# Kernel optimization log

Measured on AMD Instinct MI355X. Metric: run time of the kernel, lower is better.

The kernel has to match this reference:

```python
import jax, jax.numpy as jnp
from jax import lax

D_MODEL = 1024
BATCH = 1
SEQ = 16384
DEPTH = 2
DEC_BATCH = 128
DEC_SEQ = 4
PAST_LEN = 16384

N_MIXERS = 2
N_ATTN_LAYERS = (DEPTH + 1) // 2
N_GLA_LAYERS = DEPTH // 2
HEAD_DIM = 64
N_Q_HEADS = D_MODEL // HEAD_DIM
N_KV_HEADS = 4
GROUP = N_Q_HEADS // N_KV_HEADS
WINDOW = 128
ATTN_BLOCK = 128
GLA_HEADS = 4
GLA_DK = (D_MODEL // 2) // GLA_HEADS
GLA_DV = D_MODEL // GLA_HEADS
GLA_GATE_RANK = 16
GLA_TAU = 16.0
GLA_CHUNK = 64
D_FF = 4 * D_MODEL
ALPHA = (2.0 * DEPTH) ** 0.25
BETA = (8.0 * DEPTH) ** -0.25
LN_EPS = 1e-5


F32 = jnp.float32


def _layernorm(x, g, b):
    xf = x.astype(F32)
    mu = jnp.mean(xf, axis=-1, keepdims=True)
    var = jnp.mean(jnp.square(xf - mu), axis=-1, keepdims=True)
    return ((xf - mu) * lax.rsqrt(var + LN_EPS) * g.astype(F32) + b.astype(F32)).astype(x.dtype)


def _adaln(c, w_mod, b_mod):
    mod = jax.nn.silu(c) @ w_mod + b_mod
    shift, scale, gate = jnp.split(mod, 3, axis=-1)
    return shift[:, None, :], scale[:, None, :], gate[:, None, :]


def _alibi_slopes():
    h = jnp.arange(1, N_Q_HEADS + 1, dtype=F32)
    return jnp.exp2(-8.0 * h / N_Q_HEADS).reshape(N_KV_HEADS, GROUP)


def _attend(q, k, v, qpos, kpos, sinks):
    s = jnp.einsum('bntkgd,bnskd->bnkgts', q, k).astype(F32) * (HEAD_DIM ** -0.5)
    dist = qpos[:, :, None] - kpos[:, None, :]
    valid = (dist >= 0) & (dist <= WINDOW) & (kpos[:, None, :] >= 0)
    slopes = _alibi_slopes()
    s = s - slopes[:, :, None, None] * dist[None, :, None, None].astype(F32)
    s = jnp.where(valid[None, :, None, None], s, -jnp.inf)
    sink = jnp.broadcast_to(sinks.astype(F32).reshape(N_KV_HEADS, GROUP, 1, 1), s.shape[:-1] + (1,))
    p = jax.nn.softmax(jnp.concatenate([s, sink], axis=-1), axis=-1)[..., :-1]
    return jnp.einsum('bnkgts,bnskd->bntkgd', p.astype(v.dtype), v)


def _attn_mixer(h, w_in, w_out, sinks, cache_k, cache_v, pos0):
    B, L, _ = h.shape
    qkv = h @ w_in
    nq, nkv = N_Q_HEADS * HEAD_DIM, N_KV_HEADS * HEAD_DIM
    q, k, v = jnp.split(qkv, [nq, nq + nkv], axis=-1)
    q = q.reshape(B, L, N_KV_HEADS, GROUP, HEAD_DIM)
    k = k.reshape(B, L, N_KV_HEADS, HEAD_DIM)
    v = v.reshape(B, L, N_KV_HEADS, HEAD_DIM)
    if cache_k is None:
        nb = L // ATTN_BLOCK
        qb = q.reshape(B, nb, ATTN_BLOCK, N_KV_HEADS, GROUP, HEAD_DIM)
        kb = k.reshape(B, nb, ATTN_BLOCK, N_KV_HEADS, HEAD_DIM)
        vb = v.reshape(B, nb, ATTN_BLOCK, N_KV_HEADS, HEAD_DIM)
        padw = ((0, 0), (1, 0), (0, 0), (0, 0), (0, 0))
        kk = jnp.concatenate([jnp.pad(kb, padw)[:, :-1], kb], axis=2)
        vv = jnp.concatenate([jnp.pad(vb, padw)[:, :-1], vb], axis=2)
        qpos = pos0 + jnp.arange(L, dtype=jnp.int32).reshape(nb, ATTN_BLOCK)
        kpos = jnp.concatenate([qpos - ATTN_BLOCK, qpos], axis=1)
        o = _attend(qb, kk, vv, qpos, kpos, sinks)
        w = min(WINDOW, L)
        new_k, new_v = k[:, L - w:], v[:, L - w:]
    else:
        W = cache_k.shape[1]
        kk = jnp.concatenate([cache_k.astype(k.dtype), k], axis=1)
        vv = jnp.concatenate([cache_v.astype(v.dtype), v], axis=1)
        qpos = (pos0 + jnp.arange(L, dtype=jnp.int32))[None]
        kpos = (pos0 - W + jnp.arange(W + L, dtype=jnp.int32))[None]
        o = _attend(q[:, None], kk[:, None], vv[:, None], qpos, kpos, sinks)
        new_k, new_v = kk[:, L:], vv[:, L:]
    o = o.reshape(B, L, nq) @ w_out
    return o, new_k, new_v


def _gla_chunked(q, k, v, lg, S0):
    B, L, H, dk = q.shape
    C = min(GLA_CHUNK, L)
    pad = (-L) % C
    n = (L + pad) // C

    def blk(a):
        a = jnp.pad(a.astype(F32), ((0, 0), (0, pad), (0, 0), (0, 0)))
        return a.reshape(B, n, C, H, a.shape[-1])

    q, k, v, lg = blk(q), blk(k), blk(v), blk(lg)
    b = jnp.cumsum(lg, axis=2)
    qd = q * jnp.exp(b)
    kd = k * jnp.exp(-b)
    causal = jnp.tril(jnp.ones((C, C), dtype=bool))
    A = jnp.where(causal, jnp.einsum('bnthk,bnshk->bnhts', qd, kd), 0.0)
    o_intra = jnp.einsum('bnhts,bnshv->bnthv', A, v)
    bC = b[:, :, -1]
    kdec = k * jnp.exp(bC[:, :, None] - b)

    def step(S, inp):
        qd_c, kdec_c, v_c, bC_c = inp
        o_c = jnp.einsum('bthk,bhkv->bthv', qd_c, S)
        S = jnp.exp(bC_c)[..., None] * S + jnp.einsum('bthk,bthv->bhkv', kdec_c, v_c)
        return S, o_c

    S, o_inter = lax.scan(step, S0.astype(F32),
                          (jnp.moveaxis(qd, 1, 0), jnp.moveaxis(kdec, 1, 0),
                           jnp.moveaxis(v, 1, 0), jnp.moveaxis(bC, 1, 0)))
    o = o_intra + jnp.moveaxis(o_inter, 0, 1)
    return o.reshape(B, n * C, H, -1)[:, :L], S


def _gla_mixer(h, w_in, w_gate_up, b_gate, norm_g, w_out, S0):
    B, L, _ = h.shape
    nk, nv = GLA_HEADS * GLA_DK, GLA_HEADS * GLA_DV
    proj = h @ w_in
    q, k, v, r, gdown = jnp.split(proj, [nk, 2 * nk, 2 * nk + nv, 2 * nk + 2 * nv], axis=-1)
    lg = jax.nn.log_sigmoid((gdown @ w_gate_up + b_gate).astype(F32)) / GLA_TAU
    q = q.reshape(B, L, GLA_HEADS, GLA_DK) * (GLA_DK ** -0.5)
    k = k.reshape(B, L, GLA_HEADS, GLA_DK)
    v = v.reshape(B, L, GLA_HEADS, GLA_DV)
    lg = lg.reshape(B, L, GLA_HEADS, GLA_DK)
    if S0 is None:
        S0 = jnp.zeros((B, GLA_HEADS, GLA_DK, GLA_DV), F32)
    o, S = _gla_chunked(q, k, v, lg, S0)
    o = o * lax.rsqrt(jnp.mean(jnp.square(o), axis=-1, keepdims=True) + LN_EPS) * norm_g.astype(F32)
    o = o.reshape(B, L, nv) * jax.nn.silu(r.astype(F32))
    return o.astype(h.dtype) @ w_out, S


def _mlp(h, w1, w2):
    return jnp.square(jax.nn.relu(h @ w1)) @ w2


def _trunk(x, c, caches_k, caches_v, states, pos0, w_mod, b_mod, ln_g, ln_b,
           attn_w_in, attn_w_out, attn_sinks, gla_w_in, gla_w_gate_up, gla_b_gate,
           gla_norm_g, gla_w_out, mlp_w1, mlp_w2):
    new_k, new_v, new_s = [], [], []
    for i in range(DEPTH):
        j = i // N_MIXERS
        shift, scale, gate = _adaln(c, w_mod[i, 0], b_mod[i, 0])
        h = x * (1.0 + scale) + shift
        if i % N_MIXERS == 0:
            ck = None if caches_k is None else caches_k[j]
            cv = None if caches_v is None else caches_v[j]
            out, kn, vn = _attn_mixer(h, attn_w_in[j], attn_w_out[j], attn_sinks[j], ck, cv, pos0)
            new_k.append(kn)
            new_v.append(vn)
        else:
            s0 = None if states is None else states[j]
            out, sn = _gla_mixer(h, gla_w_in[j], gla_w_gate_up[j], gla_b_gate[j],
                                 gla_norm_g[j], gla_w_out[j], s0)
            new_s.append(sn)
        x = _layernorm(ALPHA * x + gate * out, ln_g[i, 0], ln_b[i, 0])
        shift, scale, gate = _adaln(c, w_mod[i, 1], b_mod[i, 1])
        out = _mlp(x * (1.0 + scale) + shift, mlp_w1[i], mlp_w2[i])
        x = _layernorm(ALPHA * x + gate * out, ln_g[i, 1], ln_b[i, 1])
    return x, jnp.stack(new_k), jnp.stack(new_v), jnp.stack(new_s)


def setup_inputs(seed: int = 0) -> dict:
    key = jax.random.key(seed)
    ks = jax.random.split(key, 24)
    nrm = jax.random.normal
    win = min(WINDOW, PAST_LEN)
    nq, nkv = N_Q_HEADS * HEAD_DIM, N_KV_HEADS * HEAD_DIM
    nk, nv = GLA_HEADS * GLA_DK, GLA_HEADS * GLA_DV
    attn_cols = nq + 2 * nkv
    gla_cols = 2 * nk + 2 * nv + GLA_GATE_RANK
    attn_col_scale = jnp.concatenate([jnp.ones((nq + nkv,), F32), jnp.full((nkv,), BETA, F32)])
    gla_col_scale = jnp.concatenate([jnp.ones((2 * nk,), F32), jnp.full((nv,), BETA, F32),
                                     jnp.ones((nv + GLA_GATE_RANK,), F32)])
    return {
        "x_prompt": nrm(ks[0], (BATCH, SEQ, D_MODEL), F32),
        "x_sample": nrm(ks[1], (DEC_BATCH, DEC_SEQ, D_MODEL), F32),
        "cache_k": nrm(ks[2], (N_ATTN_LAYERS, DEC_BATCH, win, N_KV_HEADS, HEAD_DIM), F32),
        "cache_v": nrm(ks[3], (N_ATTN_LAYERS, DEC_BATCH, win, N_KV_HEADS, HEAD_DIM), F32),
        "state_gla": nrm(ks[4], (N_GLA_LAYERS, DEC_BATCH, GLA_HEADS, GLA_DK, GLA_DV), F32),
        "c_prompt": nrm(ks[5], (BATCH, D_MODEL), F32),
        "c_sample": nrm(ks[6], (DEC_BATCH, D_MODEL), F32),
        "w_mod": nrm(ks[7], (DEPTH, 2, D_MODEL, 3 * D_MODEL), F32) * D_MODEL ** -0.5,
        "b_mod": nrm(ks[8], (DEPTH, 2, 3 * D_MODEL), F32) * 0.02,
        "ln_g": 1.0 + 0.02 * nrm(ks[9], (DEPTH, 2, D_MODEL), F32),
        "ln_b": 0.02 * nrm(ks[10], (DEPTH, 2, D_MODEL), F32),
        "attn_w_in": nrm(ks[11], (N_ATTN_LAYERS, D_MODEL, attn_cols), F32) * D_MODEL ** -0.5 * attn_col_scale,
        "attn_w_out": nrm(ks[12], (N_ATTN_LAYERS, nq, D_MODEL), F32) * nq ** -0.5 * BETA,
        "attn_sinks": nrm(ks[13], (N_ATTN_LAYERS, N_Q_HEADS), F32),
        "gla_w_in": nrm(ks[14], (N_GLA_LAYERS, D_MODEL, gla_cols), F32) * D_MODEL ** -0.5 * gla_col_scale,
        "gla_w_gate_up": nrm(ks[15], (N_GLA_LAYERS, GLA_GATE_RANK, nk), F32) * GLA_GATE_RANK ** -0.5,
        "gla_b_gate": 0.1 * nrm(ks[16], (N_GLA_LAYERS, nk), F32),
        "gla_norm_g": 1.0 + 0.02 * nrm(ks[17], (N_GLA_LAYERS, GLA_DV), F32),
        "gla_w_out": nrm(ks[18], (N_GLA_LAYERS, nv, D_MODEL), F32) * nv ** -0.5 * BETA,
        "mlp_w1": nrm(ks[19], (DEPTH, D_MODEL, D_FF), F32) * D_MODEL ** -0.5,
        "mlp_w2": nrm(ks[20], (DEPTH, D_FF, D_MODEL), F32) * D_FF ** -0.5 * BETA,
    }


def reference(x_prompt, x_sample, cache_k, cache_v, state_gla, c_prompt, c_sample,
              w_mod, b_mod, ln_g, ln_b, attn_w_in, attn_w_out, attn_sinks,
              gla_w_in, gla_w_gate_up, gla_b_gate, gla_norm_g, gla_w_out, mlp_w1, mlp_w2):
    y_prompt, k_p, v_p, s_p = _trunk(
        x_prompt, c_prompt, None, None, None, 0, w_mod, b_mod, ln_g, ln_b,
        attn_w_in, attn_w_out, attn_sinks, gla_w_in, gla_w_gate_up, gla_b_gate,
        gla_norm_g, gla_w_out, mlp_w1, mlp_w2)
    y_sample, k_s, v_s, s_s = _trunk(
        x_sample, c_sample, cache_k, cache_v, state_gla, PAST_LEN, w_mod, b_mod, ln_g, ln_b,
        attn_w_in, attn_w_out, attn_sinks, gla_w_in, gla_w_gate_up, gla_b_gate,
        gla_norm_g, gla_w_out, mlp_w1, mlp_w2)
    return (y_prompt, y_sample, k_p, v_p, s_p, k_s, v_s, s_s)
```

## Files before the change

kernel.hip:

```cpp
#include <hip/hip_runtime.h>
#include <hip/hip_cooperative_groups.h>
#include <cstdio>
#include <cstdint>
namespace cg = cooperative_groups;

#define LAS __attribute__((address_space(3)))
typedef unsigned short bf16_t;
typedef short bf16x8 __attribute__((ext_vector_type(8)));
typedef float f32x4 __attribute__((ext_vector_type(4)));
typedef unsigned u32x4 __attribute__((ext_vector_type(4)));
typedef unsigned u32x2 __attribute__((ext_vector_type(2)));

constexpr int D = 1024, LP = 16384, NSEQ = 128, LS = 4, RS = NSEQ * LS, R = LP + RS;
constexpr int CPAD = 256, MODN = 12288;
constexpr int NQKV = 1536, GLAN = 3088, GLANP = 3328, DFF = 4096;
constexpr float ALPHA = 1.4142135623730951f;
constexpr float LN_EPS = 1e-5f;
constexpr int NPH = 19;
constexpr int LDS_BYTES = 131072 + 1024;

constexpr size_t O_Y = 0, O_KP = 17301504, O_VP = 17334272, O_GP = 17367040, O_KS = 17498112, O_VS = 21692416, O_GS = 25886720;
constexpr size_t WS_WT_AIN = 0;
constexpr size_t WS_WT_AOUT = WS_WT_AIN + (size_t)NQKV * D * 2;
constexpr size_t WS_WT_GIN = WS_WT_AOUT + (size_t)D * D * 2;
// ... 342 lines not shown
    const float* g = p.in[9] + lnidx * D; const float* b = p.in[10] + lnidx * D;
#define COLK(k) ((((k) >> 1) * 512) + lane * 8 + ((k) & 1) * 4)
    f32x4 gv[4], bv[4];
#pragma unroll
    for (int k = 0; k < 4; ++k) { gv[k] = *(const f32x4*)(g + COLK(k)); bv[k] = *(const f32x4*)(b + COLK(k)); }
    f32x4 gm[4], bm[4];
#pragma unroll
    for (int k = 0; k < 4; ++k) { gm[k] = gv[k]; bm[k] = bv[k];
        if (nset >= 0) { const f32x4 sh = *(const f32x4*)(mod + nset * 3072 + COLK(k)), sc = *(const f32x4*)(mod + nset * 3072 + 1024 + COLK(k)) + 1.f;
            gm[k] = gv[k] * sc; bm[k] = bv[k] * sc + sh; } }
    const int rstep = nwg * 8;
    u32x4 nv[2];
    { const int row0 = wg * 8 + wave;
      nv[0] = *(const u32x4*)(Yb + (size_t)row0 * D + lane * 8); nv[1] = *(const u32x4*)(Yb + (size_t)row0 * D + 512 + lane * 8); }
    for (int row = wg * 8 + wave; row < R; row += rstep) {
        float* yr = Y + (size_t)row * D;
        f32x4 v[4]; float s = 0.f;
        if (row < LP) {
#pragma unroll
            for (int k2 = 0; k2 < 2; ++k2) { v[2 * k2] = (f32x4){bflo(nv[k2][0]), bfhi(nv[k2][0]), bflo(nv[k2][1]), bfhi(nv[k2][1])};
                v[2 * k2 + 1] = (f32x4){bflo(nv[k2][2]), bfhi(nv[k2][2]), bflo(nv[k2][3]), bfhi(nv[k2][3])}; }
            if (row + rstep < LP) { nv[0] = *(const u32x4*)(Yb + (size_t)(row + rstep) * D + lane * 8); nv[1] = *(const u32x4*)(Yb + (size_t)(row + rstep) * D + 512 + lane * 8); }
        } else {
            const float* pr = (const float*)(p.ws + WS_PART) + (size_t)(row - LP) * D;
            const float* gr = mod + (size_t)crow_of(row) * MODN + gset * 3072 + 2048;
            float mu0 = 0.f, rs0 = 1.f;
            if (lnidx > 0) { const float2 st = *(const float2*)(stats + 2 * (size_t)row); mu0 = st.x; rs0 = st.y; }
#pragma unroll
            for (int k = 0; k < 4; ++k) { const int col = COLK(k);
                f32x4 a = *(const f32x4*)(pr + col);
#pragma unroll 3
                for (int sp = 1; sp < nsplit; ++sp) a = a + *(const f32x4*)(pr + (size_t)sp * RS * D + col);
                f32x4 x;
                if (lnidx == 0) x = *(const f32x4*)(p.in[1] + (size_t)(row - LP) * D + col);
                else x = (*(const f32x4*)(yr + col) - mu0) * rs0 * *(const f32x4*)(g - D + col) + *(const f32x4*)(b - D + col);
                v[k] = x * ALPHA + *(const f32x4*)(gr + col) * a;
                if (nset >= 0) *(f32x4*)(yr + col) = v[k]; }
        }
#pragma unroll
        for (int k = 0; k < 4; ++k) s += v[k][0] + v[k][1] + v[k][2] + v[k][3];
        const float mu = wave_sum(s) * (1.f / D);
        float q = 0.f;
#pragma unroll
        for (int k = 0; k < 4; ++k) { const f32x4 d = v[k] - mu; q += d[0] * d[0] + d[1] * d[1] + d[2] * d[2] + d[3] * d[3]; }
        const float rstd = rsqrtf(wave_sum(q) * (1.f / D) + LN_EPS);
        if (nset >= 0 && lane == 0) *(float2*)(stats + 2 * (size_t)row) = make_float2(mu, rstd);
        const float* mr = mod + (size_t)crow_of(row) * MODN + (nset >= 0 ? nset * 3072 : 0);
        if (nset < 0) {
#pragma unroll
            for (int k = 0; k < 4; ++k) *(f32x4*)(yr + COLK(k)) = (v[k] - mu) * rstd * gv[k] + bv[k];
        } else {
            f32x4 h[4];
#pragma unroll
            for (int k = 0; k < 4; ++k) { const int col = COLK(k);
                if (row < LP) h[k] = (v[k] - mu) * rstd * gm[k] + bm[k];
                else { const f32x4 x = (v[k] - mu) * rstd * gv[k] + bv[k]; const f32x4 sh = *(const f32x4*)(mr + col), sc = *(const f32x4*)(mr + 1024 + col); h[k] = x * (sc + 1.f) + sh; } }
#pragma unroll
            for (int k2 = 0; k2 < 2; ++k2) { u32x4 o; o[0] = cvt_pk_bf16(h[2 * k2][0], h[2 * k2][1]); o[1] = cvt_pk_bf16(h[2 * k2][2], h[2 * k2][3]);
                o[2] = cvt_pk_bf16(h[2 * k2 + 1][0], h[2 * k2 + 1][1]); o[3] = cvt_pk_bf16(h[2 * k2 + 1][2], h[2 * k2 + 1][3]);
                *(u32x4*)(H + (size_t)row * D + k2 * 512 + lane * 8) = o; }
        }
    }
#undef COLK
}

__device__ __forceinline__ void attn_prompt_unit(const Params& p, unsigned char* shm, int unit) {
    const int tid = tidx(), lane = tid & 63, w = tid >> 6, c = lane & 15, q = lane >> 4;
    const int nb = unit >> 2, hk = unit & 3;
    const bf16_t* QKV = (const bf16_t*)(p.ws + WS_BIG);
    bf16_t* O = (bf16_t*)(p.ws + WS_H);
    bf16_t* Ks = (bf16_t*)shm;
    bf16_t* Vs = (bf16_t*)(shm + 36864);
    const int rbase = nb * 128 - 128;
#pragma unroll
    for (int i = 0; i < 4; ++i) { const int ch = tid + i * 512, s = ch >> 3, cc = ch & 7; const int grow = rbase + s;
        u32x4 v = (u32x4){0u, 0u, 0u, 0u};
        if (grow >= 0) v = *(const u32x4*)(QKV + (size_t)grow * NQKV + 1024 + hk * 64 + cc * 8);
        *(u32x4*)(Ks + s * 72 + cc * 8) = v; }
#pragma unroll
    for (int i = 0; i < 4; ++i) { const int ch = tid + i * 512, sr = ch >> 3, cc = ch & 7; const int grow = rbase + sr;
        u32x4 v = (u32x4){0u, 0u, 0u, 0u};
        if (grow >= 0) v = *(const u32x4*)(QKV + (size_t)grow * NQKV + 1280 + hk * 64 + cc * 8);
        *(u32x4*)(Vs + sr * 72 + cc * 8) = v; }
    if (nb == 127) {
        float* ok = p.out + O_KP; float* ov = p.out + O_VP;
        for (int idx = tid; idx < 128 * 64; idx += 512) { const int s = idx >> 6, d = idx & 63; const size_t row = (size_t)(LP - 128 + s);
            ok[(s * 4 + hk) * 64 + d] = bf2f(QKV[row * NQKV + 1024 + hk * 64 + d]);
            ov[(s * 4 + hk) * 64 + d] = bf2f(QKV[row * NQKV + 1280 + hk * 64 + d]); }
    }
    __syncthreads();
    bf16x8 qn[2];
#pragma unroll
    for (int kk = 0; kk < 2; ++kk) qn[kk] = *(const bf16x8*)(QKV + (size_t)(nb * 128 + (w & 3) * 32 + c) * NQKV + (hk * 4 + (w >> 2)) * 64 + kk * 32 + q * 8);
#pragma unroll 1
    for (int it = 0; it < 4; ++it) {
        const int task = w + 8 * (it >> 1), tt = it & 1;
        const int hq = hk * 4 + (task >> 2), w0 = (task & 3) * 32;
        const float slope = exp2f(-0.5f * (float)(hq + 1));
        const float sink = p.in[13][hq];
        bf16x8 qf[2];
#pragma unroll
        for (int kk = 0; kk < 2; ++kk) qf[kk] = qn[kk];
        { const int it2 = it < 3 ? it + 1 : 3, task2 = w + 8 * (it2 >> 1), tt2 = it2 & 1, hq2 = hk * 4 + (task2 >> 2), w02 = (task2 & 3) * 32;
#pragma unroll
          for (int kk = 0; kk < 2; ++kk) qn[kk] = *(const bf16x8*)(QKV + (size_t)(nb * 128 + w02 + tt2 * 16 + c) * NQKV + hq2 * 64 + kk * 32 + q * 8); }
        f32x4 sc[10];
#pragma unroll
        for (int st = 0; st < 10; ++st) {
            sc[st] = (f32x4){0.f, 0.f, 0.f, 0.f};
#pragma unroll
            for (int kk = 0; kk < 2; ++kk) {
                const bf16x8 kf = *(const bf16x8*)(Ks + (w0 + st * 16 + c) * 72 + kk * 32 + q * 8);
                sc[st] = __builtin_amdgcn_mfma_f32_16x16x32_bf16(kf, qf[kk], sc[st], 0, 0, 0);
            }
        }
        float mx = sink;
        const int tq = w0 + tt * 16 + c;
#pragma unroll
        for (int st = 0; st < 10; ++st)
#pragma unroll
            for (int e = 0; e < 4; ++e) {
                const int s = w0 + st * 16 + q * 4 + e, dist = tq + 128 - s;
                const bool valid = dist >= 0 && dist <= 128 && (nb > 0 || s >= 128);
                const float v = valid ? sc[st][e] * 0.125f - slope * (float)dist : -INFINITY;
                sc[st][e] = v; mx = fmaxf(mx, v);
            }
        mx = fmaxf(mx, __shfl_xor(mx, 16, 64)); mx = fmaxf(mx, __shfl_xor(mx, 32, 64));
        float ssum = 0.f;
#pragma unroll
        for (int st = 0; st < 10; ++st)
#pragma unroll
            for (int e = 0; e < 4; ++e) { const float pv = __expf(sc[st][e] - mx); sc[st][e] = pv; ssum += pv; }
        ssum += __shfl_xor(ssum, 16, 64); ssum += __shfl_xor(ssum, 32, 64);
        const float linv = 1.f / (ssum + __expf(sink - mx));
        f32x4 o[4];
#pragma unroll
        for (int dt = 0; dt < 4; ++dt) o[dt] = (f32x4){0.f, 0.f, 0.f, 0.f};
#pragma unroll
        for (int pp = 0; pp < 5; ++pp) {
            u32x4 pu; pu[0] = cvt_pk_bf16(sc[2 * pp][0], sc[2 * pp][1]); pu[1] = cvt_pk_bf16(sc[2 * pp][2], sc[2 * pp][3]);
            pu[2] = cvt_pk_bf16(sc[2 * pp + 1][0], sc[2 * pp + 1][1]); pu[3] = cvt_pk_bf16(sc[2 * pp + 1][2], sc[2 * pp + 1][3]);
            const bf16x8 pf = __builtin_bit_cast(bf16x8, pu);
#pragma unroll
            for (int dt = 0; dt < 4; ++dt) {
                const bf16_t* vp = Vs + (w0 + 32 * pp + 4 * q + (c >> 2)) * 72 + dt * 16 + 4 * (c & 3);
                const bf16x8 vf = tr_pair(vp, vp + 16 * 72);
                o[dt] = __builtin_amdgcn_mfma_f32_16x16x32_bf16(vf, pf, o[dt], 0, 0, 0);
            }
        }
#pragma unroll
        for (int dt = 0; dt < 4; ++dt) {
            const f32x4 v = o[dt] * linv;
            u32x2 u; u[0] = cvt_pk_bf16(v[0], v[1]); u[1] = cvt_pk_bf16(v[2], v[3]);
            *(u32x2*)(O + (size_t)(nb * 128 + w0 + tt * 16 + c) * D + hq * 64 + dt * 16 + q * 4) = u;
        }
    }
    __syncthreads();
}

__device__ __forceinline__ void attn_sample_unit(const Params& p, unsigned char* shm, int unit) {
    const int tid = tidx(), lane = tid & 63, w = tid >> 6;
    const int b = unit >> 2, hk = unit & 3;
    const bf16_t* QKV = (const bf16_t*)(p.ws + WS_BIG);
    bf16_t* O = (bf16_t*)(p.ws + WS_H);
    float* Kf = (float*)shm;
    float* Vf = Kf + 132 * 65;
    float* Qf = Vf + 132 * 65;
    float* P = Qf + 16 * 64;
    const float* ck = p.in[2]; const float* cv = p.in[3];
    float* ok = p.out + O_KS; float* ov = p.out + O_VS;
    { f32x4 kq[4], vq[4];
#pragma unroll
      for (int e = 0; e < 4; ++e) { const int ch = tid + e * 512, j = ch >> 4, c4 = (ch & 15) * 4; const size_t src = ((size_t)(b * 128 + j) * 4 + hk) * 64 + c4;
          kq[e] = *(const f32x4*)(ck + src); vq[e] = *(const f32x4*)(cv + src); }
#pragma unroll
      for (int e = 0; e < 4; ++e) { const int ch = tid + e * 512, j = ch >> 4, c4 = (ch & 15) * 4;
#pragma unroll
          for (int x = 0; x < 4; ++x) { Kf[j * 65 + c4 + x] = kq[e][x]; Vf[j * 65 + c4 + x] = vq[e][x]; }
          if (j >= 4) { const size_t dst = ((size_t)(b * 128 + j - 4) * 4 + hk) * 64 + c4; *(f32x4*)(ok + dst) = kq[e]; *(f32x4*)(ov + dst) = vq[e]; } } }
    if (tid < 256) { const int t = tid >> 6, d = tid & 63; const size_t row = (size_t)(LP + b * 4 + t);
        const float kv = bf2f(QKV[row * NQKV + 1024 + hk * 64 + d]), vv = bf2f(QKV[row * NQKV + 1280 + hk * 64 + d]);
        Kf[(128 + t) * 65 + d] = kv; Vf[(128 + t) * 65 + d] = vv;
        const size_t dst = ((size_t)(b * 128 + 124 + t) * 4 + hk) * 64 + d; ok[dst] = kv; ov[dst] = vv; }
    for (int idx = tid; idx < 16 * 64; idx += 512) { const int row = idx >> 6, d = idx & 63, g = row >> 2, t = row & 3;
        Qf[idx] = bf2f(QKV[(size_t)(LP + b * 4 + t) * NQKV + (hk * 4 + g) * 64 + d]); }
    __syncthreads();
    for (int idx = tid; idx < 16 * 132; idx += 512) { const int row = idx / 132, j = idx - row * 132, g = row >> 2, t = row & 3;
        const int dist = t + 128 - j;
        float v = -INFINITY;
        if (dist >= 0 && dist <= 128) {
            float a = 0.f;
#pragma unroll 16
            for (int d = 0; d < 64; ++d) a += Qf[row * 64 + d] * Kf[j * 65 + d];
            v = a * 0.125f - exp2f(-0.5f * (float)(hk * 4 + g + 1)) * (float)dist; }
        P[row * 136 + j] = v; }
    __syncthreads();
#pragma unroll
    for (int rr = 0; rr < 2; ++rr) { const int row = w * 2 + rr, g = row >> 2;
        const float sink = p.in[13][hk * 4 + g];
        float v0 = P[row * 136 + lane], v1 = P[row * 136 + 64 + lane], v2 = lane < 4 ? P[row * 136 + 128 + lane] : -INFINITY;
        const float m = fmaxf(wave_max(fmaxf(fmaxf(v0, v1), v2)), sink);
        v0 = __expf(v0 - m); v1 = __expf(v1 - m); v2 = __expf(v2 - m);
        const float inv = 1.f / (wave_sum(v0 + v1 + v2) + __expf(sink - m));
        P[row * 136 + lane] = v0 * inv; P[row * 136 + 64 + lane] = v1 * inv; if (lane < 4) P[row * 136 + 128 + lane] = v2 * inv; }
    __syncthreads();
#pragma unroll
    for (int rr = 0; rr < 2; ++rr) { const int idx = tid + rr * 512, row = idx >> 6, d = idx & 63, g = row >> 2, t = row & 3;
        float a = 0.f;
        for (int j = 0; j < 132; ++j) a += P[row * 136 + j] * Vf[j * 65 + d];
        O[(size_t)(LP + b * 4 + t) * D + (hk * 4 + g) * 64 + d] = (bf16_t)(cvt_pk_bf16(a, 0.f) & 0xffffu); }
    __syncthreads();
}

constexpr int G_QD = 0;
constexpr int G_KD = 17408;
constexpr int G_KDT = 34816;
constexpr int G_VT = 53248;
constexpr int G_AM = 90112;
constexpr int G_GD = 99328;
constexpr int G_EBC = 103424;
constexpr int G_SEG = 103936;
constexpr int G_RED = 105984;

__device__ __forceinline__ float log_sigmoid(float z) { return fminf(z, 0.f) - __logf(1.f + __expf(-fabsf(z))); }

template <bool FULL>
__device__ __forceinline__ float gla_preamble(const bf16_t* PROJ, unsigned char* shm, int r0, int h, const float (&wup)[16], float bg) {
    const int tid = tidx();
    bf16_t* QD = (bf16_t*)(shm + G_QD); bf16_t* KD = (bf16_t*)(shm + G_KD); bf16_t* KDT = (bf16_t*)(shm + G_KDT); bf16_t* VT = (bf16_t*)(shm + G_VT);
    float* GD = (float*)(shm + G_GD); float* EBC = (float*)(shm + G_EBC); float* SEG = (float*)(shm + G_SEG);
#pragma unroll
    for (int e = 0; e < 2; ++e) { const int idx = tid + e * 512, t = idx >> 4, j = idx & 15; GD[idx] = bf2f(PROJ[(size_t)(r0 + t) * GLANP + 3072 + j]); }
    const int i = tid & 127, seg = tid >> 7;
    unsigned short kraw[16], qraw[16];
#pragma unroll
    for (int tt = 0; tt < 16; ++tt) { const size_t rr = (size_t)(r0 + seg * 16 + tt) * GLANP + h * 128 + i; kraw[tt] = PROJ[rr + 512]; if (FULL) qraw[tt] = PROJ[rr]; }
#pragma unroll
    for (int e = 0; e < 4; ++e) { const int ch = tid + e * 512, t = ch >> 5, cc = ch & 31;
        *(u32x4*)(VT + t * 264 + cc * 8) = *(const u32x4*)(PROJ + (size_t)(r0 + t) * GLANP + 1024 + h * 256 + cc * 8); }
    __syncthreads();
    float bl[16]; float run = 0.f;
#pragma unroll
    for (int tt = 0; tt < 16; ++tt) { const int t = seg * 16 + tt; float z = bg;
#pragma unroll
        for (int j = 0; j < 16; ++j) z += GD[t * 16 + j] * wup[j];
        run += log_sigmoid(z) * (1.f / 16.f); bl[tt] = run; }
    SEG[seg * 128 + i] = run;
    __syncthreads();
    float pre = 0.f, tot = 0.f;
#pragma unroll
    for (int s = 0; s < 4; ++s) { const float v = SEG[s * 128 + i]; tot += v; if (s < seg) pre += v; }
    float kdv[16];
#pragma unroll
    for (int tt = 0; tt < 16; ++tt) { const int t = seg * 16 + tt; const float bt = pre + bl[tt];
        const float kv = bf2f(kraw[tt]);
        kdv[tt] = kv * __expf(tot - bt);
        if (FULL) {
            const float qv = bf2f(qraw[tt]) * 0.08838834764831845f;
            QD[t * 136 + i] = (bf16_t)(cvt_pk_bf16(qv * __expf(bt), 0.f) & 0xffffu);
            KD[t * 136 + i] = (bf16_t)(cvt_pk_bf16(kv * __expf(-bt), 0.f) & 0xffffu);
        } }
    { u32x4 v0, v1;
      v0[0] = cvt_pk_bf16(kdv[0], kdv[1]); v0[1] = cvt_pk_bf16(kdv[2], kdv[3]); v0[2] = cvt_pk_bf16(kdv[4], kdv[5]); v0[3] = cvt_pk_bf16(kdv[6], kdv[7]);
      v1[0] = cvt_pk_bf16(kdv[8], kdv[9]); v1[1] = cvt_pk_bf16(kdv[10], kdv[11]); v1[2] = cvt_pk_bf16(kdv[12], kdv[13]); v1[3] = cvt_pk_bf16(kdv[14], kdv[15]);
      *(u32x4*)(KDT + i * 72 + seg * 16) = v0; *(u32x4*)(KDT + i * 72 + seg * 16 + 8) = v1; }
    if (seg == 0) EBC[i] = __expf(tot);
    __syncthreads();
    return tot;
}

__device__ __forceinline__ void gla_state_update(f32x4 (&S)[8][2], unsigned char* shm, int w, int c, int q) {
    const bf16_t* KDT = (const bf16_t*)(shm + G_KDT); const bf16_t* VT = (const bf16_t*)(shm + G_VT); const float* EBC = (const float*)(shm + G_EBC);
#pragma unroll
    for (int ib = 0; ib < 8; ++ib) { const f32x4 eb = *(const f32x4*)(EBC + ib * 16 + q * 4); S[ib][0] = S[ib][0] * eb; S[ib][1] = S[ib][1] * eb; }
#pragma unroll
    for (int kk = 0; kk < 2; ++kk) {
        bf16x8 vf[2];
#pragma unroll
        for (int jb = 0; jb < 2; ++jb) { const bf16_t* vp = VT + (kk * 32 + 8 * q + (c >> 2)) * 264 + w * 32 + jb * 16 + 4 * (c & 3); vf[jb] = tr_pair(vp, vp + 4 * 264); }
#pragma unroll
        for (int ib = 0; ib < 8; ++ib) { const bf16x8 kf = *(const bf16x8*)(KDT + (ib * 16 + c) * 72 + kk * 32 + q * 8);
            S[ib][0] = __builtin_amdgcn_mfma_f32_16x16x32_bf16(kf, vf[0], S[ib][0], 0, 0, 0);
            S[ib][1] = __builtin_amdgcn_mfma_f32_16x16x32_bf16(kf, vf[1], S[ib][1], 0, 0, 0); }
    }
}

__device__ __forceinline__ void gla_g1_item(const Params& p, unsigned char* shm, int item) {
    const int tid = tidx(), lane = tid & 63, w = tid >> 6, c = lane & 15, q = lane >> 4;
    const int sc = item >> 2, h = item & 3;
    const bf16_t* PROJ = (const bf16_t*)(p.ws + WS_BIG);
    float* GST = (float*)(p.ws + WS_GST); float* GDEC = (float*)(p.ws + WS_GDEC);
    float wup[16]; const int i = tid & 127;
#pragma unroll
// ... 222 lines not shown
__device__ __forceinline__ void xcd_barrier(const XcdBarrier& b) {
    asm volatile("s_waitcnt vmcnt(0)" ::: "memory");
    __syncthreads();
    if (threadIdx.x == 0) {
        unsigned* bar = b.bar;
        __builtin_amdgcn_s_waitcnt(0);
        unsigned nloc = b.st[0], nx = b.st[1];
        if (nloc == 0u) { xcd_barrier_complete(bar, b.x, nloc, nx); b.st[0] = nloc; b.st[1] = nx; }
        const unsigned old = xb_add(&bar[XB_XSUB(b.x)], 1u);
        const unsigned gen = old / nloc;
        if (old + 1u == (gen + 1u) * nloc) {
            __builtin_amdgcn_fence(__ATOMIC_RELEASE, "agent");
            asm volatile("s_waitcnt vmcnt(0)" ::: "memory");
            const unsigned og = xb_add(&bar[XB_TOP], 1u);
            const unsigned tg = og / nx;
            if (og + 1u == (tg + 1u) * nx) xb_add(&bar[XB_TOPGEN], 1u);
            else XB_SPIN(xb_ld(&bar[XB_TOPGEN]) == tg, bar);
            __builtin_amdgcn_fence(__ATOMIC_ACQUIRE, "agent");
            xb_add(&bar[XB_XGEN(b.x)], 1u);
            asm volatile("s_waitcnt vmcnt(0)" ::: "memory");
        } else {
            XB_SPIN(xb_ld(&bar[XB_XGEN(b.x)]) == gen, bar);
            __builtin_amdgcn_fence(__ATOMIC_ACQUIRE, "agent");
            asm volatile("s_waitcnt vmcnt(0)" ::: "memory");
        }
    }
    __syncthreads();
}

#ifndef USE_XB
#define USE_XB 1
#endif
#ifndef REP_MASK
#define REP_MASK 0u
#endif
#ifndef EXTRA_SYNCS
#define EXTRA_SYNCS 0
#endif
#ifndef PROBE_LN
#define PROBE_LN 0
#endif
#ifndef PROBE_GS
#define PROBE_GS 0
#endif
#ifndef PROBE_W2
#define PROBE_W2 0
#endif
#ifndef ONLY_PH
#define ONLY_PH -1
#endif
#define PHSEL(n) (ONLY_PH < 0 || ONLY_PH == (n))
__global__ void __launch_bounds__(512, 2) mega(Params p) {
    extern __shared__ __attribute__((aligned(16))) unsigned char shm[];
    cg::grid_group grid = cg::this_grid();
    const int wg = blockIdx.x, nwg = gridDim.x;
    unsigned char* ws = p.ws;
    const float* MOD = (const float*)(ws + WS_MOD);
    bf16_t* Hb = (bf16_t*)(ws + WS_H);
    bf16_t* BIG = (bf16_t*)(ws + WS_BIG);
    LAS unsigned char* lds = (LAS unsigned char*)shm;
    volatile LAS unsigned* xst = (volatile LAS unsigned*)(lds + 131072);
    if (threadIdx.x == 0) { xst[0] = 0u; xst[1] = 0u; }
    __syncthreads();
    const XcdBarrier xb = xcd_barrier_post((unsigned*)(ws + WS_CTL), xst);
#define GSYNC() do { if (USE_XB) xcd_barrier(xb); else grid.sync(); } while (0)
#define PH(n) if (PHSEL(n))
    if (p.ph_lo == 0x7fffffff) grid.sync();
    PH(0) phase_prep(p, shm, wg, nwg, 0);
    GSYNC();
    PH(1) { pg8::Gemm g{(const bf16_t*)(ws + WS_CMAT), BIG, CPAD, MODN, D, D}; pg8::StaticOrder S; S.init(CPAD, MODN, nwg, wg);
            pg8::EpiF32 E{(float*)(ws + WS_MOD), MODN, p.in[8]}; pg8::gemm_phase(lds, g, S, E); }
    PH(0) if (wg >= 48) phase_prep(p, shm, wg - 48, nwg - 48, 1);
    GSYNC();
    PH(2) phase_mod0(p, wg, nwg);
    GSYNC();
#pragma unroll 1
    for (int l = 0; l < 2; ++l) {
        PH(3) { const int N = l ? GLANP : NQKV;
                pg8::Gemm g{Hb, (const bf16_t*)(ws + (l ? WS_WT_GIN : WS_WT_AIN)), R, N, D, D}; pg8::StaticOrder S; S.init(R, N, nwg, wg);
                pg8::EpiBf16 E{BIG, N, 0}; pg8::gemm_phase(lds, g, S, E); }
        PH(0) if (l == 0 && wg >= 140) phase_prep(p, shm, wg - 140, nwg - 140, 2);
        GSYNC();
        if (l == 0) {
            PH(4) for (int u = wg; u < 512 + 512; u += nwg) { if (u < 512) attn_prompt_unit(p, shm, u); else attn_sample_unit(p, shm, u - 512); }
            GSYNC();
        } else {
            PH(11) for (int u = wg; u < 256; u += nwg) gla_g1_item(p, shm, u);
            GSYNC();
            PH(12) { gla_g2(p, wg, nwg); for (int u = wg; u < 512; u += nwg) gla_sample_item(p, shm, u); }
            GSYNC();
            PH(13) for (int u = wg; u < 256; u += nwg) gla_g3_item(p, shm, u);
            GSYNC();
        }
        PH(5) { pg8::Gemm g{Hb, (const bf16_t*)(ws + (l ? WS_WT_GOUT : WS_WT_AOUT)), R, D, D, 256}; pg8::SplitOrder S; S.init(D, 4, nwg, wg);
                pg8::EpiResid E{(bf16_t*)(ws + WS_YB), l ? nullptr : p.in[0], MOD + (2 * l) * 3072 + 2048, (float*)(ws + WS_PART), p.in[9] + 1 * D, p.in[10] + 1 * D, (const float*)(ws + WS_STATS)}; pg8::gemm_phase(lds, g, S, E); }
        GSYNC();
        PH(6) phase_ln(p, 2 * l, 2 * l + 1, 4, 2 * l, wg, nwg);
        GSYNC();
        PH(7) { pg8::Gemm g{Hb, (const bf16_t*)(ws + WS_WT_W1) + (size_t)l * DFF * D, R, DFF, D, D}; pg8::StaticOrder S; S.init(R, DFF, nwg, wg);
                pg8::EpiBf16 E{BIG, DFF, 1}; pg8::gemm_phase(lds, g, S, E); }
        GSYNC();
        PH(8) { pg8::Gemm g{BIG, (const bf16_t*)(ws + WS_WT_W2) + (size_t)l * D * DFF, R, D, DFF, 256}; pg8::SplitOrder S; S.init(D, 16, nwg, wg);
                pg8::EpiResid E{(bf16_t*)(ws + WS_YB), nullptr, MOD + (l * 2 + 1) * 3072 + 2048, (float*)(ws + WS_PART), p.in[9] + (l * 2) * D, p.in[10] + (l * 2) * D, (const float*)(ws + WS_STATS)}; pg8::gemm_phase(lds, g, S, E); }
        GSYNC();
        PH(9) phase_ln(p, 2 * l + 1, l ? -1 : 2, 16, 2 * l + 1, wg, nwg);
        if (l == 0) GSYNC();
    }
}

#ifndef MK_ONE_LAUNCH
#define MK_ONE_LAUNCH 1
#endif

extern "C" void kernel_launch(void* const* d_in, const int* in_sizes, int n_in, void* d_out, int out_size, void* d_ws, size_t ws_size, hipStream_t stream) {
    static int grid = 0;
    if (grid == 0) {
        if (n_in != 21 || ws_size < WS_END) { fprintf(stderr, "kernel_launch: unexpected n_in %d or ws_size %zu (< %zu)\n", n_in, ws_size, (size_t)WS_END); grid = -1; return; }
        int dev = 0, cus = 0, per_cu = 0;
        hipGetDevice(&dev);
        hipDeviceGetAttribute(&cus, hipDeviceAttributeMultiprocessorCount, dev);
        if (hipFuncSetAttribute((const void*)mega, hipFuncAttributeMaxDynamicSharedMemorySize, LDS_BYTES) != hipSuccess) { fprintf(stderr, "kernel_launch: hipFuncSetAttribute failed\n"); grid = -1; return; }
        if (hipOccupancyMaxActiveBlocksPerMultiprocessor(&per_cu, (const void*)mega, 512, LDS_BYTES) != hipSuccess || per_cu < 1) { fprintf(stderr, "kernel_launch: occupancy query failed (%d)\n", per_cu); per_cu = 1; }
        (void)hipGetLastError();
        grid = cus * per_cu;
    }
    if (grid < 0) return;
    if (hipMemsetAsync((char*)d_ws + WS_CTL, 0, CTL_BYTES, stream) != hipSuccess) { fprintf(stderr, "kernel_launch: memset failed\n"); return; }
    Params p{};
    for (int i = 0; i < 21; ++i) p.in[i] = (const float*)d_in[i];
    p.out = (float*)d_out; p.ws = (unsigned char*)d_ws;
#if MK_ONE_LAUNCH
    p.ph_lo = 0; p.ph_hi = NPH;
    void* args[] = {&p};
    hipError_t e = hipLaunchCooperativeKernel((const void*)mega, dim3(grid), dim3(512), args, LDS_BYTES, stream);
    if (e != hipSuccess) fprintf(stderr, "cooperative launch failed: %s (grid %d)\n", hipGetErrorString(e), grid);
#else
    for (int ph = 0; ph < NPH; ++ph) {
        p.ph_lo = ph; p.ph_hi = ph + 1;
        hipLaunchKernelGGL(mega, dim3(grid), dim3(512), LDS_BYTES, stream, p);
    }
#endif
}
```

Baseline: 1.344 ms.

## Move sample attention to MFMA and trim prompt attention band tiles

Decode-time sliding-window attention moves from scalar fp32 dot products in LDS to bf16 MFMA tiles. Two (batch, kv-head) units are packed per workgroup, so the sample work items drop from 512 to 256. Prompt attention now shifts its key base by the query sub-tile, computing 9 score tiles instead of 10 with a simpler mask and ALiBi bias built from FMAs. The prompt KV-cache export reads from LDS with vector stores instead of strided global loads. Sample scores now use bf16 K/V, which adds rounding error compared with the earlier fp32 path.

```diff
diff --git a/kernel.hip b/kernel.hip
--- a/kernel.hip
+++ b/kernel.hip
@@ -448,13 +448,16 @@
         u32x4 v = (u32x4){0u, 0u, 0u, 0u};
         if (grow >= 0) v = *(const u32x4*)(QKV + (size_t)grow * NQKV + 1280 + hk * 64 + cc * 8);
         *(u32x4*)(Vs + sr * 72 + cc * 8) = v; }
+    __syncthreads();
     if (nb == 127) {
         float* ok = p.out + O_KP; float* ov = p.out + O_VP;
-        for (int idx = tid; idx < 128 * 64; idx += 512) { const int s = idx >> 6, d = idx & 63; const size_t row = (size_t)(LP - 128 + s);
-            ok[(s * 4 + hk) * 64 + d] = bf2f(QKV[row * NQKV + 1024 + hk * 64 + d]);
-            ov[(s * 4 + hk) * 64 + d] = bf2f(QKV[row * NQKV + 1280 + hk * 64 + d]); }
-    }
-    __syncthreads();
+#pragma unroll
+        for (int e = 0; e < 2; ++e) { const int ch = tid + e * 512, sr = ch >> 3, cc = ch & 7;
+            const u32x4 kr = *(const u32x4*)(Ks + (128 + sr) * 72 + cc * 8), vr = *(const u32x4*)(Vs + (128 + sr) * 72 + cc * 8);
+            float* kd = ok + (sr * 4 + hk) * 64 + cc * 8; float* vd = ov + (sr * 4 + hk) * 64 + cc * 8;
+            *(f32x4*)kd = (f32x4){bflo(kr[0]), bfhi(kr[0]), bflo(kr[1]), bfhi(kr[1])}; *(f32x4*)(kd + 4) = (f32x4){bflo(kr[2]), bfhi(kr[2]), bflo(kr[3]), bfhi(kr[3])};
+            *(f32x4*)vd = (f32x4){bflo(vr[0]), bfhi(vr[0]), bflo(vr[1]), bfhi(vr[1])}; *(f32x4*)(vd + 4) = (f32x4){bflo(vr[2]), bfhi(vr[2]), bflo(vr[3]), bfhi(vr[3])}; }
+    }
     bf16x8 qn[2];
 #pragma unroll
     for (int kk = 0; kk < 2; ++kk) qn[kk] = *(const bf16x8*)(QKV + (size_t)(nb * 128 + (w & 3) * 32 + c) * NQKV + (hk * 4 + (w >> 2)) * 64 + kk * 32 + q * 8);
@@ -470,25 +473,121 @@
         { const int it2 = it < 3 ? it + 1 : 3, task2 = w + 8 * (it2 >> 1), tt2 = it2 & 1, hq2 = hk * 4 + (task2 >> 2), w02 = (task2 & 3) * 32;
 #pragma unroll
           for (int kk = 0; kk < 2; ++kk) qn[kk] = *(const bf16x8*)(QKV + (size_t)(nb * 128 + w02 + tt2 * 16 + c) * NQKV + hq2 * 64 + kk * 32 + q * 8); }
+        const int kb = w0 + 16 * tt;
+        f32x4 sc[9];
+#pragma unroll
+        for (int x = 0; x < 9; ++x) {
+            sc[x] = (f32x4){0.f, 0.f, 0.f, 0.f};
+#pragma unroll
+            for (int kk = 0; kk < 2; ++kk) {
+                const bf16x8 kf = *(const bf16x8*)(Ks + (kb + x * 16 + c) * 72 + kk * 32 + q * 8);
+                sc[x] = __builtin_amdgcn_mfma_f32_16x16x32_bf16(kf, qf[kk], sc[x], 0, 0, 0);
+            }
+        }
+        const int hi = c + 128 - 4 * q;
+        int lo = hi - 128; if (nb == 0) lo = max(lo, 128 - kb - 4 * q);
+        const unsigned span = (unsigned)(hi - lo);
+        const float c0 = -slope * (float)hi;
+        float mx = sink;
+#pragma unroll
+        for (int x = 0; x < 9; ++x)
+#pragma unroll
+            for (int e = 0; e < 4; ++e) {
+                const int k = 16 * x + e;
+                const float bias = __builtin_fmaf(slope, (float)k, c0);
+                const float v = ((unsigned)(k - lo) <= span) ? __builtin_fmaf(sc[x][e], 0.125f, bias) : -INFINITY;
+                sc[x][e] = v; mx = fmaxf(mx, v);
+            }
+        mx = fmaxf(mx, __shfl_xor(mx, 16, 64)); mx = fmaxf(mx, __shfl_xor(mx, 32, 64));
+        float ssum = 0.f;
+#pragma unroll
+        for (int x = 0; x < 9; ++x)
+#pragma unroll
+            for (int e = 0; e < 4; ++e) { const float pv = __expf(sc[x][e] - mx); sc[x][e] = pv; ssum += pv; }
+        ssum += __shfl_xor(ssum, 16, 64); ssum += __shfl_xor(ssum, 32, 64);
+        const float linv = 1.f / (ssum + __expf(sink - mx));
+        f32x4 o[4];
+#pragma unroll
+        for (int dt = 0; dt < 4; ++dt) o[dt] = (f32x4){0.f, 0.f, 0.f, 0.f};
+#pragma unroll
+        for (int pp = 0; pp < 5; ++pp) {
+            u32x4 pu; pu[0] = cvt_pk_bf16(sc[2 * pp][0], sc[2 * pp][1]); pu[1] = cvt_pk_bf16(sc[2 * pp][2], sc[2 * pp][3]);
+            if (pp < 4) { pu[2] = cvt_pk_bf16(sc[2 * pp + 1][0], sc[2 * pp + 1][1]); pu[3] = cvt_pk_bf16(sc[2 * pp + 1][2], sc[2 * pp + 1][3]); }
+            else { pu[2] = 0u; pu[3] = 0u; }
+            const bf16x8 pf = __builtin_bit_cast(bf16x8, pu);
+#pragma unroll
+            for (int dt = 0; dt < 4; ++dt) {
+                const bf16_t* vp = Vs + (kb + 32 * pp + 4 * q + (c >> 2)) * 72 + dt * 16 + 4 * (c & 3);
+                const bf16x8 vf = tr_pair(vp, pp < 4 ? vp + 16 * 72 : vp);
+                o[dt] = __builtin_amdgcn_mfma_f32_16x16x32_bf16(vf, pf, o[dt], 0, 0, 0);
+            }
+        }
+#pragma unroll
+        for (int dt = 0; dt < 4; ++dt) {
+            const f32x4 v = o[dt] * linv;
+            u32x2 u; u[0] = cvt_pk_bf16(v[0], v[1]); u[1] = cvt_pk_bf16(v[2], v[3]);
+            *(u32x2*)(O + (size_t)(nb * 128 + w0 + tt * 16 + c) * D + hq * 64 + dt * 16 + q * 4) = u;
+        }
+    }
+    __syncthreads();
+}
+
+__device__ __forceinline__ void attn_sample_pair(const Params& p, unsigned char* shm, int pair) {
+    const int tid = tidx(), lane = tid & 63, w = tid >> 6, c = lane & 15, q = lane >> 4;
+    const int half = w >> 2, lt = tid & 255, unit = pair * 2 + half;
+    const int b = unit >> 2, hk = unit & 3;
+    const bf16_t* QKV = (const bf16_t*)(p.ws + WS_BIG);
+    bf16_t* O = (bf16_t*)(p.ws + WS_H);
+    bf16_t* Ks = (bf16_t*)(shm + half * 46080);
+    bf16_t* Vs = Ks + 160 * 72;
+    const float* ck = p.in[2]; const float* cv = p.in[3];
+    float* ok = p.out + O_KS; float* ov = p.out + O_VS;
+    { f32x4 kq[8], vq[8];
+#pragma unroll
+      for (int e = 0; e < 8; ++e) { const int ch = lt + e * 256, j = ch >> 4, c4 = (ch & 15) * 4; const size_t src = ((size_t)(b * 128 + j) * 4 + hk) * 64 + c4;
+          kq[e] = *(const f32x4*)(ck + src); vq[e] = *(const f32x4*)(cv + src); }
+#pragma unroll
+      for (int e = 0; e < 8; ++e) { const int ch = lt + e * 256, j = ch >> 4, c4 = (ch & 15) * 4;
+          u32x2 kb, vb; kb[0] = cvt_pk_bf16(kq[e][0], kq[e][1]); kb[1] = cvt_pk_bf16(kq[e][2], kq[e][3]); vb[0] = cvt_pk_bf16(vq[e][0], vq[e][1]); vb[1] = cvt_pk_bf16(vq[e][2], vq[e][3]);
+          *(u32x2*)(Ks + j * 72 + c4) = kb; *(u32x2*)(Vs + j * 72 + c4) = vb;
+          if (j >= 4) { const size_t dst = ((size_t)(b * 128 + j - 4) * 4 + hk) * 64 + c4; *(f32x4*)(ok + dst) = kq[e]; *(f32x4*)(ov + dst) = vq[e]; } } }
+    if (lt < 64) {
+        const int isv = lt >> 5, t = (lt >> 3) & 3, c8 = (lt & 7) * 8; const size_t row = (size_t)(LP + b * 4 + t);
+        const u32x4 raw = *(const u32x4*)(QKV + row * NQKV + 1024 + isv * 256 + hk * 64 + c8);
+        *(u32x4*)((isv ? Vs : Ks) + (128 + t) * 72 + c8) = raw;
+        float* dst = (isv ? ov : ok) + ((size_t)(b * 128 + 124 + t) * 4 + hk) * 64 + c8;
+        *(f32x4*)dst = (f32x4){bflo(raw[0]), bfhi(raw[0]), bflo(raw[1]), bfhi(raw[1])}; *(f32x4*)(dst + 4) = (f32x4){bflo(raw[2]), bfhi(raw[2]), bflo(raw[3]), bfhi(raw[3])};
+    } else if (lt < 64 + 28 * 2) {
+        const int z = lt - 64, isv = z / 28, r = 132 + z % 28;
+        bf16_t* dst = (isv ? Vs : Ks) + r * 72;
+#pragma unroll
+        for (int x = 0; x < 8; ++x) *(u32x4*)(dst + x * 8) = (u32x4){0u, 0u, 0u, 0u};
+    }
+    __syncthreads();
+    if ((w & 3) == 0) {
+        const int hq = hk * 4 + (c >> 2), t = c & 3;
+        const float slope = exp2f(-0.5f * (float)(hq + 1));
+        const float sink = p.in[13][hq];
+        bf16x8 qf[2];
+#pragma unroll
+        for (int kk = 0; kk < 2; ++kk) qf[kk] = *(const bf16x8*)(QKV + (size_t)(LP + b * 4 + t) * NQKV + hq * 64 + kk * 32 + q * 8);
         f32x4 sc[10];
 #pragma unroll
         for (int st = 0; st < 10; ++st) {
             sc[st] = (f32x4){0.f, 0.f, 0.f, 0.f};
 #pragma unroll
             for (int kk = 0; kk < 2; ++kk) {
-                const bf16x8 kf = *(const bf16x8*)(Ks + (w0 + st * 16 + c) * 72 + kk * 32 + q * 8);
+                const bf16x8 kf = *(const bf16x8*)(Ks + (st * 16 + c) * 72 + kk * 32 + q * 8);
                 sc[st] = __builtin_amdgcn_mfma_f32_16x16x32_bf16(kf, qf[kk], sc[st], 0, 0, 0);
             }
         }
         float mx = sink;
-        const int tq = w0 + tt * 16 + c;
 #pragma unroll
         for (int st = 0; st < 10; ++st)
 #pragma unroll
             for (int e = 0; e < 4; ++e) {
-                const int s = w0 + st * 16 + q * 4 + e, dist = tq + 128 - s;
-                const bool valid = dist >= 0 && dist <= 128 && (nb > 0 || s >= 128);
-                const float v = valid ? sc[st][e] * 0.125f - slope * (float)dist : -INFINITY;
+                const int dist = t + 128 - (st * 16 + q * 4 + e);
+                const float v = (dist >= 0 && dist <= 128) ? sc[st][e] * 0.125f - slope * (float)dist : -INFINITY;
                 sc[st][e] = v; mx = fmaxf(mx, v);
             }
         mx = fmaxf(mx, __shfl_xor(mx, 16, 64)); mx = fmaxf(mx, __shfl_xor(mx, 32, 64));
@@ -509,7 +608,7 @@
             const bf16x8 pf = __builtin_bit_cast(bf16x8, pu);
 #pragma unroll
             for (int dt = 0; dt < 4; ++dt) {
-                const bf16_t* vp = Vs + (w0 + 32 * pp + 4 * q + (c >> 2)) * 72 + dt * 16 + 4 * (c & 3);
+                const bf16_t* vp = Vs + (32 * pp + 4 * q + (c >> 2)) * 72 + dt * 16 + 4 * (c & 3);
                 const bf16x8 vf = tr_pair(vp, vp + 16 * 72);
                 o[dt] = __builtin_amdgcn_mfma_f32_16x16x32_bf16(vf, pf, o[dt], 0, 0, 0);
             }
@@ -518,63 +617,9 @@
         for (int dt = 0; dt < 4; ++dt) {
             const f32x4 v = o[dt] * linv;
             u32x2 u; u[0] = cvt_pk_bf16(v[0], v[1]); u[1] = cvt_pk_bf16(v[2], v[3]);
-            *(u32x2*)(O + (size_t)(nb * 128 + w0 + tt * 16 + c) * D + hq * 64 + dt * 16 + q * 4) = u;
-        }
-    }
-    __syncthreads();
-}
-
-__device__ __forceinline__ void attn_sample_unit(const Params& p, unsigned char* shm, int unit) {
-    const int tid = tidx(), lane = tid & 63, w = tid >> 6;
-    const int b = unit >> 2, hk = unit & 3;
-    const bf16_t* QKV = (const bf16_t*)(p.ws + WS_BIG);
-    bf16_t* O = (bf16_t*)(p.ws + WS_H);
-    float* Kf = (float*)shm;
-    float* Vf = Kf + 132 * 65;
-    float* Qf = Vf + 132 * 65;
-    float* P = Qf + 16 * 64;
-    const float* ck = p.in[2]; const float* cv = p.in[3];
-    float* ok = p.out + O_KS; float* ov = p.out + O_VS;
-    { f32x4 kq[4], vq[4];
-#pragma unroll
-      for (int e = 0; e < 4; ++e) { const int ch = tid + e * 512, j = ch >> 4, c4 = (ch & 15) * 4; const size_t src = ((size_t)(b * 128 + j) * 4 + hk) * 64 + c4;
-          kq[e] = *(const f32x4*)(ck + src); vq[e] = *(const f32x4*)(cv + src); }
-#pragma unroll
-      for (int e = 0; e < 4; ++e) { const int ch = tid + e * 512, j = ch >> 4, c4 = (ch & 15) * 4;
-#pragma unroll
-          for (int x = 0; x < 4; ++x) { Kf[j * 65 + c4 + x] = kq[e][x]; Vf[j * 65 + c4 + x] = vq[e][x]; }
-          if (j >= 4) { const size_t dst = ((size_t)(b * 128 + j - 4) * 4 + hk) * 64 + c4; *(f32x4*)(ok + dst) = kq[e]; *(f32x4*)(ov + dst) = vq[e]; } } }
-    if (tid < 256) { const int t = tid >> 6, d = tid & 63; const size_t row = (size_t)(LP + b * 4 + t);
-        const float kv = bf2f(QKV[row * NQKV + 1024 + hk * 64 + d]), vv = bf2f(QKV[row * NQKV + 1280 + hk * 64 + d]);
-        Kf[(128 + t) * 65 + d] = kv; Vf[(128 + t) * 65 + d] = vv;
-        const size_t dst = ((size_t)(b * 128 + 124 + t) * 4 + hk) * 64 + d; ok[dst] = kv; ov[dst] = vv; }
-    for (int idx = tid; idx < 16 * 64; idx += 512) { const int row = idx >> 6, d = idx & 63, g = row >> 2, t = row & 3;
-        Qf[idx] = bf2f(QKV[(size_t)(LP + b * 4 + t) * NQKV + (hk * 4 + g) * 64 + d]); }
-    __syncthreads();
-    for (int idx = tid; idx < 16 * 132; idx += 512) { const int row = idx / 132, j = idx - row * 132, g = row >> 2, t = row & 3;
-        const int dist = t + 128 - j;
-        float v = -INFINITY;
-        if (dist >= 0 && dist <= 128) {
-            float a = 0.f;
-#pragma unroll 16
-            for (int d = 0; d < 64; ++d) a += Qf[row * 64 + d] * Kf[j * 65 + d];
-            v = a * 0.125f - exp2f(-0.5f * (float)(hk * 4 + g + 1)) * (float)dist; }
-        P[row * 136 + j] = v; }
-    __syncthreads();
-#pragma unroll
-    for (int rr = 0; rr < 2; ++rr) { const int row = w * 2 + rr, g = row >> 2;
-        const float sink = p.in[13][hk * 4 + g];
-        float v0 = P[row * 136 + lane], v1 = P[row * 136 + 64 + lane], v2 = lane < 4 ? P[row * 136 + 128 + lane] : -INFINITY;
-        const float m = fmaxf(wave_max(fmaxf(fmaxf(v0, v1), v2)), sink);
-        v0 = __expf(v0 - m); v1 = __expf(v1 - m); v2 = __expf(v2 - m);
-        const float inv = 1.f / (wave_sum(v0 + v1 + v2) + __expf(sink - m));
-        P[row * 136 + lane] = v0 * inv; P[row * 136 + 64 + lane] = v1 * inv; if (lane < 4) P[row * 136 + 128 + lane] = v2 * inv; }
-    __syncthreads();
-#pragma unroll
-    for (int rr = 0; rr < 2; ++rr) { const int idx = tid + rr * 512, row = idx >> 6, d = idx & 63, g = row >> 2, t = row & 3;
-        float a = 0.f;
-        for (int j = 0; j < 132; ++j) a += P[row * 136 + j] * Vf[j * 65 + d];
-        O[(size_t)(LP + b * 4 + t) * D + (hk * 4 + g) * 64 + d] = (bf16_t)(cvt_pk_bf16(a, 0.f) & 0xffffu); }
+            *(u32x2*)(O + (size_t)(LP + b * 4 + t) * D + hq * 64 + dt * 16 + q * 4) = u;
+        }
+    }
     __syncthreads();
 }
 
@@ -963,7 +1008,7 @@
         PH(0) if (l == 0 && wg >= 140) phase_prep(p, shm, wg - 140, nwg - 140, 2);
         GSYNC();
         if (l == 0) {
-            PH(4) for (int u = wg; u < 512 + 512; u += nwg) { if (u < 512) attn_prompt_unit(p, shm, u); else attn_sample_unit(p, shm, u - 512); }
+            PH(4) for (int u = wg; u < 512 + 256; u += nwg) { if (u < 512) attn_prompt_unit(p, shm, u); else attn_sample_pair(p, shm, u - 512); }
             GSYNC();
         } else {
             PH(11) for (int u = wg; u < 256; u += nwg) gla_g1_item(p, shm, u);
```

New measurement: 1.322 ms. No clear change (-1.6%).
